# Kernel optimization log

Measured on AMD Instinct MI355X. Metric: run time of the kernel, lower is better.

## Reference

```python
"""Two-layer interleaved hybrid streaming-encoder trunk (chunk-causal, CHUNK = 64).

Layer i uses token mixer (i mod 2): layer 0 = multi-scale retention (RetNet,
chunkwise-recurrent form), layer 1 = Mamba-2 SSD mixer (grouped B/C, causal
depthwise conv, SiLU gate, chunked scan). Every layer is followed by a dense
squared-ReLU MLP. Every sub-layer uses sandwich RMSNorm:
    h = h + RMSNorm_post(sublayer(RMSNorm_pre(h))).

Inputs : x (BATCH, SEQ, D_MODEL) float32 plus per-layer parameters (stacked on a
         leading layer axis per parameter family).
Output : (BATCH, SEQ, D_MODEL).
"""
import math
import jax, jax.numpy as jnp
from jax import lax

D_MODEL = 2048
BATCH = 2
SEQ = 8192
DEPTH = 2

CHUNK = 64
N_MIXERS = 2
N_RET_LAYERS = (DEPTH + 1) // 2
N_SSD_LAYERS = DEPTH // 2
RMS_EPS = 1e-6

RET_HEAD_DK = 256
RET_HEADS = D_MODEL // RET_HEAD_DK
RET_QK = RET_HEADS * RET_HEAD_DK
RET_HEAD_DV = 2 * RET_HEAD_DK
RET_V = RET_HEADS * RET_HEAD_DV
RET_IN = 2 * RET_QK + 2 * RET_V
ROPE_BASE = 10000.0
GN_EPS = 1e-5

SSD_EXPAND = 2
SSD_D_INNER = SSD_EXPAND * D_MODEL
SSD_HEADDIM = 64
SSD_HEADS = SSD_D_INNER // SSD_HEADDIM
SSD_GROUPS = 8
SSD_HEADS_PER_GROUP = SSD_HEADS // SSD_GROUPS
SSD_STATE = 128
SSD_CONV_W = 4
SSD_CONV_DIM = SSD_D_INNER + 2 * SSD_GROUPS * SSD_STATE
SSD_IN = SSD_D_INNER + SSD_CONV_DIM + SSD_HEADS
SSD_NORM_GROUPS = SSD_GROUPS

D_FF = 4 * D_MODEL


def rms_norm(x, w):
    xf = x.astype(jnp.float32)
    y = xf * lax.rsqrt(jnp.mean(xf * xf, axis=-1, keepdims=True) + RMS_EPS)
    return (y * w.astype(jnp.float32)).astype(x.dtype)


def to_chunks(t):
    b, s = t.shape[:2]
    return jnp.moveaxis(t.reshape(b, s // CHUNK, CHUNK, *t.shape[2:]), 1, 0)


def from_chunks(t):
    t = jnp.moveaxis(t, 0, 1)
    return t.reshape(t.shape[0], t.shape[1] * t.shape[2], *t.shape[3:])


def rotary(t, pos):
    half = t.shape[-1] // 2
    inv_freq = ROPE_BASE ** (-jnp.arange(half, dtype=jnp.float32) / half)
    ang = pos.astype(jnp.float32)[:, None] * inv_freq[None, :]
    cos = jnp.cos(ang)[None, :, None, :]
    sin = jnp.sin(ang)[None, :, None, :]
    t1, t2 = t[..., :half], t[..., half:]
    return jnp.concatenate([t1 * cos - t2 * sin, t1 * sin + t2 * cos], axis=-1)


def retention_mixer(u, w_in, gn_w, w_out):
    """Multi-scale retention, chunkwise-recurrent, chunk-causal.
    Within a chunk: decay gamma^|n-m| (whole chunk visible); across chunks the
    standard RetNet recurrence R_i = gamma^B R_{i-1} + K^T (V * zeta)."""
    b, s, _ = u.shape
    f32 = jnp.float32
    proj = u @ w_in
    q, k, v, g = jnp.split(proj, [RET_QK, 2 * RET_QK, 2 * RET_QK + RET_V], axis=-1)
    pos = jnp.arange(s)
    q = rotary(q.astype(f32).reshape(b, s, RET_HEADS, RET_HEAD_DK), pos)
    k = rotary(k.astype(f32).reshape(b, s, RET_HEADS, RET_HEAD_DK), pos) * (RET_HEAD_DK ** -0.5)
    v = v.astype(f32).reshape(b, s, RET_HEADS, RET_HEAD_DV)

    log_gamma = jnp.log1p(-jnp.exp2(-5.0 - jnp.arange(RET_HEADS, dtype=f32)))
    idx = jnp.arange(CHUNK, dtype=f32)
    dist = jnp.abs(idx[:, None] - idx[None, :])
    dmat = jnp.exp(dist[None] * log_gamma[:, None, None])
    xi = jnp.exp((idx[:, None] + 1.0) * log_gamma[None, :])
    zeta = jnp.exp((CHUNK - 1.0 - idx)[:, None] * log_gamma[None, :])
    chunk_decay = jnp.exp(CHUNK * log_gamma)

    def step(state, inp):
        qc, kc, vc = inp
        scores = jnp.einsum('blhd,bmhd->bhlm', qc, kc) * dmat[None]
        inner = jnp.einsum('bhlm,bmhv->blhv', scores, vc)
        cross = jnp.einsum('blhd,bhdv->blhv', qc, state) * xi[None, :, :, None]
        state = state * chunk_decay[None, :, None, None] + jnp.einsum(
            'bmhd,bmhv->bhdv', kc * zeta[None, :, :, None], vc)
        return state, inner + cross

    state0 = jnp.zeros((b, RET_HEADS, RET_HEAD_DK, RET_HEAD_DV), f32)
    _, o = lax.scan(step, state0, (to_chunks(q), to_chunks(k), to_chunks(v)))
    o = from_chunks(o)
    mu = jnp.mean(o, axis=-1, keepdims=True)
    var = jnp.mean(jnp.square(o - mu), axis=-1, keepdims=True)
    o = ((o - mu) * lax.rsqrt(var + GN_EPS)).reshape(b, s, RET_V) * gn_w.astype(f32)
    y = jax.nn.silu(g.astype(f32)) * o
    return y.astype(u.dtype) @ w_out


def causal_depthwise_conv(t, w, bias):
    s = t.shape[1]
    width = w.shape[0]
    tp = jnp.pad(t, ((0, 0), (width - 1, 0), (0, 0)))
    out = bias[None, None, :]
    for tap in range(width):
        out = out + tp[:, tap:tap + s, :] * w[tap][None, None, :]
    return out


def ssd_mixer(u, w_in, conv_w, conv_b, dt_bias, a_log, d_skip, norm_w, w_out):
    """Mamba-2 SSD mixer with grouped B/C, chunked scan over CHUNK-frame chunks."""
    b, s, _ = u.shape
    f32 = jnp.float32
    G, R, P, N = SSD_GROUPS, SSD_HEADS_PER_GROUP, SSD_HEADDIM, SSD_STATE
    proj = u @ w_in
    z, xbc, dt = jnp.split(proj, [SSD_D_INNER, SSD_D_INNER + SSD_CONV_DIM], axis=-1)
    xbc = jax.nn.silu(causal_depthwise_conv(xbc, conv_w, conv_b))
    xs, bm, cm = jnp.split(xbc, [SSD_D_INNER, SSD_D_INNER + G * N], axis=-1)
    xs = xs.astype(f32).reshape(b, s, G, R, P)
    bm = bm.astype(f32).reshape(b, s, G, N)
    cm = cm.astype(f32).reshape(b, s, G, N)
    dt = jax.nn.softplus(dt.astype(f32) + dt_bias.astype(f32)).reshape(b, s, G, R)
    a = -jnp.exp(a_log.astype(f32)).reshape(G, R)
    da = dt * a[None, None]
    xdt = xs * dt[..., None]
    tril = jnp.tril(jnp.ones((CHUNK, CHUNK), dtype=bool))

    def step(state, inp):
        xc, ac, bc, cc = inp
        acum = jnp.cumsum(ac, axis=1)
        seg = acum[:, :, None] - acum[:, None, :]
        lmat = jnp.exp(jnp.where(tril[None, :, :, None, None], seg, -jnp.inf))
        cb = jnp.einsum('blgn,bsgn->blsg', cc, bc)
        y_diag = jnp.einsum('blsgr,bsgrp->blgrp', cb[..., None] * lmat, xc)
        y_off = jnp.einsum('blgn,bgrpn->blgrp', cc, state) * jnp.exp(acum)[..., None]
        decay_to_end = jnp.exp(acum[:, -1:] - acum)
        state = state * jnp.exp(acum[:, -1])[..., None, None] + jnp.einsum(
            'bsgn,bsgrp->bgrpn', bc, xc * decay_to_end[..., None])
        return state, y_diag + y_off

    state0 = jnp.zeros((b, G, R, P, N), f32)
    _, ys = lax.scan(step, state0, (to_chunks(xdt), to_chunks(da), to_chunks(bm), to_chunks(cm)))
    y = from_chunks(ys) + d_skip.astype(f32).reshape(G, R)[None, None, :, :, None] * xs
    y = y.reshape(b, s, SSD_D_INNER) * jax.nn.silu(z.astype(f32))
    yg = y.reshape(b, s, SSD_NORM_GROUPS, SSD_D_INNER // SSD_NORM_GROUPS)
    yg = yg * lax.rsqrt(jnp.mean(yg * yg, axis=-1, keepdims=True) + RMS_EPS)
    y = yg.reshape(b, s, SSD_D_INNER) * norm_w.astype(f32)
    return y.astype(u.dtype) @ w_out


def sq_relu_mlp(u, w_up, w_down):
    h = jax.nn.relu(u @ w_up)
    return (h * h) @ w_down


def setup_inputs(seed: int = 0) -> dict:
    key = jax.random.key(seed)
    ks = jax.random.split(key, 20)
    f32 = jnp.float32

    def nrm(k, shape, scale):
        return jax.random.normal(k, shape, f32) * scale

    def gain(k, shape):
        return 1.0 + 0.05 * jax.random.normal(k, shape, f32)

    x = jax.random.normal(ks[0], (BATCH, SEQ, D_MODEL), f32)
    norm_mix_pre = gain(ks[1], (DEPTH, D_MODEL))
    norm_mix_post = gain(ks[2], (DEPTH, D_MODEL))
    norm_ffn_pre = gain(ks[3], (DEPTH, D_MODEL))
    norm_ffn_post = gain(ks[4], (DEPTH, D_MODEL))

    ret_w_in = nrm(ks[5], (N_RET_LAYERS, D_MODEL, RET_IN), D_MODEL ** -0.5)
    ret_gn_w = gain(ks[6], (N_RET_LAYERS, RET_V))
    ret_w_out = nrm(ks[7], (N_RET_LAYERS, RET_V, D_MODEL), RET_V ** -0.5)

    ssd_w_in = nrm(ks[8], (N_SSD_LAYERS, D_MODEL, SSD_IN), D_MODEL ** -0.5)
    ssd_conv_w = nrm(ks[9], (N_SSD_LAYERS, SSD_CONV_W, SSD_CONV_DIM), SSD_CONV_W ** -0.5)
    ssd_conv_b = nrm(ks[10], (N_SSD_LAYERS, SSD_CONV_DIM), 0.02)
    dt0 = jnp.exp(jax.random.uniform(ks[11], (N_SSD_LAYERS, SSD_HEADS), f32,
                                     math.log(1e-3), math.log(1e-1)))
    ssd_dt_bias = dt0 + jnp.log(-jnp.expm1(-dt0))
    ssd_a_log = jnp.log(jax.random.uniform(ks[12], (N_SSD_LAYERS, SSD_HEADS), f32, 1.0, 16.0))
    ssd_d = gain(ks[13], (N_SSD_LAYERS, SSD_HEADS))
    ssd_norm_w = gain(ks[14], (N_SSD_LAYERS, SSD_D_INNER))
    ssd_w_out = nrm(ks[15], (N_SSD_LAYERS, SSD_D_INNER, D_MODEL), SSD_D_INNER ** -0.5)

    mlp_w_up = nrm(ks[16], (DEPTH, D_MODEL, D_FF), D_MODEL ** -0.5)
    mlp_w_down = nrm(ks[17], (DEPTH, D_FF, D_MODEL), D_FF ** -0.5)

    return {"x": x,
            "norm_mix_pre": norm_mix_pre, "norm_mix_post": norm_mix_post,
            "norm_ffn_pre": norm_ffn_pre, "norm_ffn_post": norm_ffn_post,
            "ret_w_in": ret_w_in, "ret_gn_w": ret_gn_w, "ret_w_out": ret_w_out,
            "ssd_w_in": ssd_w_in, "ssd_conv_w": ssd_conv_w, "ssd_conv_b": ssd_conv_b,
            "ssd_dt_bias": ssd_dt_bias, "ssd_a_log": ssd_a_log, "ssd_d": ssd_d,
            "ssd_norm_w": ssd_norm_w, "ssd_w_out": ssd_w_out,
            "mlp_w_up": mlp_w_up, "mlp_w_down": mlp_w_down}


def reference(x, norm_mix_pre, norm_mix_post, norm_ffn_pre, norm_ffn_post,
              ret_w_in, ret_gn_w, ret_w_out,
              ssd_w_in, ssd_conv_w, ssd_conv_b, ssd_dt_bias, ssd_a_log, ssd_d,
              ssd_norm_w, ssd_w_out, mlp_w_up, mlp_w_down):
    h = x
    for i in range(DEPTH):
        j = i // N_MIXERS
        u = rms_norm(h, norm_mix_pre[i])
        if i % N_MIXERS == 0:
            m = retention_mixer(u, ret_w_in[j], ret_gn_w[j], ret_w_out[j])
        else:
            m = ssd_mixer(u, ssd_w_in[j], ssd_conv_w[j], ssd_conv_b[j], ssd_dt_bias[j],
                          ssd_a_log[j], ssd_d[j], ssd_norm_w[j], ssd_w_out[j])
        h = h + rms_norm(m, norm_mix_post[i])
        u = rms_norm(h, norm_ffn_pre[i])
        h = h + rms_norm(sq_relu_mlp(u, mlp_w_up[i], mlp_w_down[i]), norm_ffn_post[i])
    return h
```

## Files before the change

kernel.hip:

```cpp
#include <hip/hip_runtime.h>
#include <hip/hip_cooperative_groups.h>
#include <cstdio>
namespace cg = cooperative_groups;

#define LAS __attribute__((address_space(3)))
typedef unsigned short bf16_t;
typedef short bf16x8 __attribute__((ext_vector_type(8)));
typedef short s16x4 __attribute__((ext_vector_type(4)));
typedef float f32x4 __attribute__((ext_vector_type(4)));
typedef float f32x2 __attribute__((ext_vector_type(2)));
typedef unsigned u32x4 __attribute__((ext_vector_type(4)));
typedef unsigned u32x2 __attribute__((ext_vector_type(2)));

constexpr int T = 16384, DM = 2048, SEQ = 8192;
constexpr int RIN = 12288;
constexpr int SIN = 10304, SINP = 10496;
constexpr int DFF = 8192;
constexpr int NTHREADS = 512;
constexpr int LDS_BYTES = 131072;

constexpr size_t OFF_WA = 0;
constexpr size_t OFF_WB = 50331648;
constexpr size_t OFF_ACT = OFF_WB + 33554432;
constexpr size_t ACT_BYTES = 402653184;
// ... 113 lines not shown
#define PG8_STAGE(bufoff, gbase, voff) do { _Pragma("unroll") for (int _i = 0; _i < 2; ++_i) \
        __builtin_amdgcn_global_load_lds((const unsigned*)((const char*)(gbase) + (voff)[_i]), (LAS unsigned*)(lds + (bufoff) + ldsw + _i * 8192), 16, 0, 0); } while (0)
#define PG8_LDA(dst, b, h) do { _Pragma("unroll") for (int m = 0; m < 4; ++m) _Pragma("unroll") for (int k = 0; k < 2; ++k) dst[m][k] = *(const LAS bf16x8*)(lds + PG8_SA(b, h) + aoff + m * 2048 + k * 1024); } while (0)
#define PG8_LDB(dst, b, h) do { _Pragma("unroll") for (int n = 0; n < 2; ++n) _Pragma("unroll") for (int k = 0; k < 2; ++k) dst[n][k] = *(const LAS bf16x8*)(lds + PG8_SB(b, h) + boff + n * 2048 + k * 1024); } while (0)
#define PG8_MMA(ai, bj, At, Bt) do { __builtin_amdgcn_s_setprio(1); _Pragma("unroll") for (int m = 0; m < 4; ++m) _Pragma("unroll") for (int n = 0; n < 2; ++n) _Pragma("unroll") for (int k = 0; k < 2; ++k) \
        acc[ai][bj][m][n] = __builtin_amdgcn_mfma_f32_16x16x32_bf16(Bt[n][k], At[m][k], acc[ai][bj][m][n], 0, 0, 0); __builtin_amdgcn_s_setprio(0); } while (0)
#define PG8_WAIT_V(n) asm volatile("s_waitcnt vmcnt(" #n ")" ::: "memory")
#define PG8_WAIT_L(n) asm volatile("s_waitcnt lgkmcnt(" #n ")" ::: "memory")
#define PG8_BAR __builtin_amdgcn_s_barrier()
#define PG8_SCHED __builtin_amdgcn_sched_barrier(0)
    Unit cur, nxt; int ui = 0;
    if (!S.next(0, cur)) return;
    f32x4 acc[2][2][4][2];
#pragma unroll
    for (int a = 0; a < 2; ++a)
#pragma unroll
        for (int b = 0; b < 2; ++b)
#pragma unroll
            for (int m = 0; m < 4; ++m)
#pragma unroll
                for (int n = 0; n < 2; ++n) acc[a][b][m][n] = (f32x4){0.f, 0.f, 0.f, 0.f};
    bf16x8 At[4][2], B0[2][2], B1[2][2];
    const char* cA = (const char*)g.A + (size_t)cur.pm * tstepA; const char* cB = (const char*)g.Bt + (size_t)cur.pn * tstepB;
    PG8_STAGE(PG8_SB(0, 0), cB, voffB); PG8_STAGE(PG8_SA(0, 0), cA, voffA); PG8_STAGE(PG8_SB(0, 1), cB + hstepB, voffB); PG8_STAGE(PG8_SA(0, 1), cA + hstepA, voffA);
    if (wr == 1) PG8_BAR;
    PG8_WAIT_V(4); PG8_BAR;
    PG8_STAGE(PG8_SB(1, 0), cB + kstep, voffB); PG8_STAGE(PG8_SA(1, 0), cA + kstep, voffA); PG8_STAGE(PG8_SB(1, 1), cB + hstepB + kstep, voffB);
    PG8_WAIT_V(6); PG8_BAR;
    for (;;) {
        const bool has_next = S.next(ui + 1, nxt);
        const char* nA = has_next ? (const char*)g.A + (size_t)nxt.pm * tstepA : cA; const char* nB = has_next ? (const char*)g.Bt + (size_t)nxt.pn * tstepB : cB;
        for (int t = 0; t < nt; t += 2) {
            const bool last = (t == nt - 2);
            const char* a1 = cA + (size_t)(t + 1) * kstep;
            const char* a2 = last ? nA : cA + (size_t)(t + 2) * kstep; const char* b2 = last ? nB : cB + (size_t)(t + 2) * kstep;
            const char* a3 = a2 + kstep; const char* b3 = b2 + kstep;
            PG8_LDB(B0, 0, 0); PG8_SCHED; PG8_LDA(At, 0, 0); PG8_STAGE(PG8_SA(1, 1), a1 + hstepA, voffA);
            PG8_WAIT_L(8); PG8_BAR; PG8_WAIT_L(0); PG8_MMA(0, 0, At, B0); PG8_BAR; PG8_SCHED;
            PG8_LDB(B1, 0, 1); PG8_STAGE(PG8_SB(0, 0), b2, voffB);
            PG8_BAR; PG8_WAIT_L(0); PG8_MMA(0, 1, At, B1); PG8_BAR;
            PG8_LDA(At, 0, 1); PG8_STAGE(PG8_SA(0, 0), a2, voffA);
            PG8_BAR; PG8_WAIT_L(0); PG8_MMA(1, 0, At, B0); PG8_BAR; PG8_SCHED;
            PG8_STAGE(PG8_SB(0, 1), b2 + hstepB, voffB);
            PG8_WAIT_V(6); PG8_BAR; PG8_MMA(1, 1, At, B1); PG8_BAR;
            PG8_LDB(B0, 1, 0); PG8_SCHED; PG8_LDA(At, 1, 0); PG8_STAGE(PG8_SA(0, 1), a2 + hstepA, voffA);
            PG8_WAIT_L(8); PG8_BAR; PG8_WAIT_L(0); PG8_MMA(0, 0, At, B0); PG8_BAR; PG8_SCHED;
            PG8_LDB(B1, 1, 1); PG8_STAGE(PG8_SB(1, 0), b3, voffB);
            PG8_BAR; PG8_WAIT_L(0); PG8_MMA(0, 1, At, B1); PG8_BAR;
            PG8_LDA(At, 1, 1); PG8_STAGE(PG8_SA(1, 0), a3, voffA);
            PG8_BAR; PG8_WAIT_L(0); PG8_MMA(1, 0, At, B0); PG8_BAR; PG8_SCHED;
            PG8_STAGE(PG8_SB(1, 1), b3 + hstepB, voffB);
            PG8_WAIT_V(6); PG8_BAR; PG8_MMA(1, 1, At, B1); PG8_BAR;
        }
        epilogue<KIND>(g, acc, cur, wr, wc, fr, fq);
        if (!has_next) break;
#pragma unroll
        for (int a = 0; a < 2; ++a)
#pragma unroll
            for (int b = 0; b < 2; ++b)
#pragma unroll
                for (int m = 0; m < 4; ++m)
#pragma unroll
                    for (int n = 0; n < 2; ++n) acc[a][b][m][n] = (f32x4){0.f, 0.f, 0.f, 0.f};
        cur = nxt; cA = nA; cB = nB; ++ui;
    }
    PG8_WAIT_V(0);
    if (wr == 0) PG8_BAR;
    PG8_BAR;
#undef PG8_SA
#undef PG8_SB
#undef PG8_STAGE
#undef PG8_LDA
#undef PG8_LDB
#undef PG8_MMA
#undef PG8_WAIT_V
#undef PG8_WAIT_L
#undef PG8_BAR
#undef PG8_SCHED
}
}

struct ConvDesc { const float* src; bf16_t* dst; int K, Nsrc, Ndst, permq; };
__device__ __forceinline__ void convert_w(const ConvDesc& c, LAS unsigned char* lds, int wg, int G) {
    LAS float* tl = (LAS float*)lds;
    const int tid = otid();
    const int nkt = c.K / 64, nnt = c.Ndst / 64;
    for (int u = wg; u < nkt * nnt; u += G) {
        const int nt = u % nnt, kt = u / nnt, k0 = kt * 64, n0 = nt * 64;
        {
            const int n = tid & 63, nn = n0 + n;
            int sc = nn;
            if (c.permq && nn < 4096) { const int cc = nn & 255; sc = (nn & ~255) + (cc & 1) * 128 + (cc >> 1); }
            const bool ok = nn < c.Nsrc;
            const float* sp = c.src + (size_t)k0 * c.Nsrc + sc;
#pragma unroll
            for (int i = 0; i < 8; ++i) { const int k = i * 8 + (tid >> 6); tl[k * 65 + n] = ok ? sp[(size_t)k * c.Nsrc] : 0.f; }
        }
        __syncthreads();
        {
            const int n = tid >> 3, kb = tid & 7;
            float f[8];
#pragma unroll
            for (int e = 0; e < 8; ++e) f[e] = tl[(kb * 8 + e) * 65 + n];
            u32x4 w; w.x = pk2(f[0], f[1]); w.y = pk2(f[2], f[3]); w.z = pk2(f[4], f[5]); w.w = pk2(f[6], f[7]);
            *(u32x4*)(c.dst + (size_t)(n0 + n) * c.K + k0 + kb * 8) = w;
        }
        __syncthreads();
    }
}

struct NormDesc { int mode; const float* m; const float* hres; float* hout; const float* wpost; const float* wpre; bf16_t* ub; };
__device__ __forceinline__ void norm_pass(const NormDesc& d, int wg, int G) {
    const int tid_ = otid(); const int wave = tid_ >> 6, lane = tid_ & 63;
    for (int row = wg * 8 + wave; row < T; row += G * 8) {
        const size_t ro = (size_t)row * DM;
        f32x4 v[8]; float ss = 0.f;
#pragma unroll
        for (int i = 0; i < 8; ++i) { v[i] = *(const f32x4*)(d.m + ro + (i * 64 + lane) * 4); ss += v[i][0] * v[i][0] + v[i][1] * v[i][1] + v[i][2] * v[i][2] + v[i][3] * v[i][3]; }
        ss = wave_sum(ss);
        const float r = rsqrtf(ss * (1.0f / DM) + 1e-6f);
        if (d.mode == 0) {
#pragma unroll
            for (int i = 0; i < 8; ++i) { const int c = (i * 64 + lane) * 4; const f32x4 w = *(const f32x4*)(d.wpre + c);
                u32x2 o; o.x = pk2(v[i][0] * r * w[0], v[i][1] * r * w[1]); o.y = pk2(v[i][2] * r * w[2], v[i][3] * r * w[3]);
                *(u32x2*)(d.ub + ro + c) = o; }
        } else {
            float s2 = 0.f;
#pragma unroll
            for (int i = 0; i < 8; ++i) { const int c = (i * 64 + lane) * 4; const f32x4 w = *(const f32x4*)(d.wpost + c); const f32x4 h = *(const f32x4*)(d.hres + ro + c);
                f32x4 o; o[0] = h[0] + v[i][0] * r * w[0]; o[1] = h[1] + v[i][1] * r * w[1]; o[2] = h[2] + v[i][2] * r * w[2]; o[3] = h[3] + v[i][3] * r * w[3];
                v[i] = o; s2 += o[0] * o[0] + o[1] * o[1] + o[2] * o[2] + o[3] * o[3];
                *(f32x4*)(d.hout + ro + c) = o; }
            if (d.mode == 1) {
                s2 = wave_sum(s2);
                const float r2 = rsqrtf(s2 * (1.0f / DM) + 1e-6f);
#pragma unroll
                for (int i = 0; i < 8; ++i) { const int c = (i * 64 + lane) * 4; const f32x4 w = *(const f32x4*)(d.wpre + c);
                    u32x2 o; o.x = pk2(v[i][0] * r2 * w[0], v[i][1] * r2 * w[1]); o.y = pk2(v[i][2] * r2 * w[2], v[i][3] * r2 * w[3]);
                    *(u32x2*)(d.ub + ro + c) = o; }
            }
        }
    }
}

__device__ __forceinline__ void rot_table(float* rot, int wg, int G) {
    for (int e = wg * NTHREADS + otid(); e < SEQ * 128; e += G * NTHREADS) {
        const int pos = e >> 7, jf = e & 127;
        const float inv = exp2f(-(float)jf * (13.287712379549449f / 128.0f));
        const float ang = (float)pos * inv;
        const double a = (double)ang; const double k = rint(a * 0.15915494309189535); const float rf = (float)(a - k * 6.283185307179586);
        f32x2 cs; cs.x = cosf(rf); cs.y = sinf(rf);
        *(f32x2*)(rot + 2 * (size_t)e) = cs;
    }
}

__device__ __forceinline__ void ret_scan(bf16_t* proj, LAS unsigned char* lds, int wg, int G) {
    const int tid = otid(), lane = tid & 63, wid = __builtin_amdgcn_readfirstlane(tid >> 6), fr = lane & 15, fq = lane >> 4;
    constexpr int QS = 528, VS = 80, PS = 144;
    LAS unsigned char* Qs = lds; LAS unsigned char* Ks = lds + 33792; LAS unsigned char* Vs = lds + 67584; LAS unsigned char* Vz = lds + 72704;
    LAS unsigned char* Ps = lds + 77824; LAS unsigned char* St = lds + 87040;
    const int lm = wid >> 1, c2 = wid & 1;
    for (int unit = wg; unit < 256; unit += G) {
        const int xc = unit & 7, ii = unit >> 3, bh = xc * 2 + (ii >> 4), vs = ii & 15, b = bh >> 3, h = bh & 7;
        const float lg = log1pf(-exp2f(-5.0f - (float)h));
        float dm[2][4], xi[4];
#pragma unroll
        for (int j = 0; j < 4; ++j) { const int l = lm * 16 + fq * 4 + j; xi[j] = expf((float)(l + 1) * lg);
#pragma unroll
            for (int t = 0; t < 2; ++t) { const int m = (c2 * 2 + t) * 16 + fr; const int dd = l > m ? l - m : m - l; dm[t][j] = expf((float)dd * lg); } }
        const float cdecay = expf(64.0f * lg);
        const int vrow = (tid & 255) >> 2, vch = tid & 3;
        const float zeta = expf((float)(63 - vrow) * lg);
        f32x4 accS[2][2];
#pragma unroll
        for (int a = 0; a < 2; ++a)
#pragma unroll
            for (int c = 0; c < 2; ++c) accS[a][c] = (f32x4){0.f, 0.f, 0.f, 0.f};
        for (int i = tid; i < 16896 / 4; i += NTHREADS) ((LAS unsigned*)St)[i] = 0u;
        const bf16_t* qb = proj + (size_t)(b * SEQ) * RIN + h * 256;
        const bf16_t* kb = qb + 2048;
        bf16_t* vb = proj + (size_t)(b * SEQ) * RIN + 4096 + h * 512 + vs * 32;
        u32x4 rq[4], rk[4], rv;
#pragma unroll
        for (int i = 0; i < 4; ++i) { const int idx = i * 512 + tid, row = idx >> 5, ch = idx & 31; rq[i] = *(const u32x4*)(qb + (size_t)row * RIN + ch * 8); rk[i] = *(const u32x4*)(kb + (size_t)row * RIN + ch * 8); }
        rv = (u32x4){0u, 0u, 0u, 0u};
        if (tid < 256) rv = *(const u32x4*)(vb + (size_t)vrow * RIN + vch * 8);
        for (int c = 0; c < 128; ++c) {
#pragma unroll
            for (int i = 0; i < 4; ++i) { const int idx = i * 512 + tid, row = idx >> 5, ch = idx & 31; *(LAS u32x4*)(Qs + row * QS + ch * 16) = rq[i]; *(LAS u32x4*)(Ks + row * QS + ch * 16) = rk[i]; }
            if (tid < 256) {
                *(LAS u32x4*)(Vs + vrow * VS + vch * 16) = rv;
                u32x4 z; z.x = pk2(bflo(rv.x) * zeta, bfhi(rv.x) * zeta); z.y = pk2(bflo(rv.y) * zeta, bfhi(rv.y) * zeta);
                z.z = pk2(bflo(rv.z) * zeta, bfhi(rv.z) * zeta); z.w = pk2(bflo(rv.w) * zeta, bfhi(rv.w) * zeta);
                *(LAS u32x4*)(Vz + vrow * VS + vch * 16) = z;
            }
            __syncthreads();
            if (c + 1 < 128) {
                const size_t ro = (size_t)(c + 1) * 64 * RIN;
#pragma unroll
                for (int i = 0; i < 4; ++i) { const int idx = i * 512 + tid, row = idx >> 5, ch = idx & 31; rq[i] = *(const u32x4*)(qb + ro + (size_t)row * RIN + ch * 8); rk[i] = *(const u32x4*)(kb + ro + (size_t)row * RIN + ch * 8); }
                if (tid < 256) rv = *(const u32x4*)(vb + ro + (size_t)vrow * RIN + vch * 8);
            }
            f32x4 aP0 = {0.f, 0.f, 0.f, 0.f}, aP1 = {0.f, 0.f, 0.f, 0.f}, aX = {0.f, 0.f, 0.f, 0.f};
#pragma unroll
            for (int ks = 0; ks < 8; ++ks) {
                const bf16x8 a = *(const LAS bf16x8*)(Qs + (lm * 16 + fr) * QS + ks * 64 + fq * 16);
                const bf16x8 b0 = *(const LAS bf16x8*)(Ks + ((c2 * 2 + 0) * 16 + fr) * QS + ks * 64 + fq * 16);
                const bf16x8 b1 = *(const LAS bf16x8*)(Ks + ((c2 * 2 + 1) * 16 + fr) * QS + ks * 64 + fq * 16);
                const bf16x8 bs = *(const LAS bf16x8*)(St + (c2 * 16 + fr) * QS + ks * 64 + fq * 16);
                aP0 = __builtin_amdgcn_mfma_f32_16x16x32_bf16(a, b0, aP0, 0, 0, 0);
                aP1 = __builtin_amdgcn_mfma_f32_16x16x32_bf16(a, b1, aP1, 0, 0, 0);
                aX = __builtin_amdgcn_mfma_f32_16x16x32_bf16(a, bs, aX, 0, 0, 0);
            }
#pragma unroll
            for (int j = 0; j < 4; ++j) { const int l = lm * 16 + fq * 4 + j;
                *(LAS bf16_t*)(Ps + l * PS + ((c2 * 2 + 0) * 16 + fr) * 2) = (bf16_t)f2bf(aP0[j] * dm[0][j]);
                *(LAS bf16_t*)(Ps + l * PS + ((c2 * 2 + 1) * 16 + fr) * 2) = (bf16_t)f2bf(aP1[j] * dm[1][j]); }
            __syncthreads();
            f32x4 aI = {0.f, 0.f, 0.f, 0.f};
#pragma unroll
            for (int ks = 0; ks < 2; ++ks) {
                const bf16x8 a = *(const LAS bf16x8*)(Ps + (lm * 16 + fr) * PS + ks * 64 + fq * 16);
                const bf16x8 bv = tr_frag(Vs, VS, ks * 32, c2 * 16, lane);
// ... 168 lines not shown
                const bf16x8 b1 = *(const LAS bf16x8*)(Bs + ((c2 * 2 + 1) * 16 + fr) * CS + ks * 64 + fq * 16);
                const bf16x8 bs = *(const LAS bf16x8*)(Sts + (c2 * 16 + fr) * CS + ks * 64 + fq * 16);
                aW0 = __builtin_amdgcn_mfma_f32_16x16x32_bf16(a, b0, aW0, 0, 0, 0);
                aW1 = __builtin_amdgcn_mfma_f32_16x16x32_bf16(a, b1, aW1, 0, 0, 0);
                aY = __builtin_amdgcn_mfma_f32_16x16x32_bf16(a, bs, aY, 0, 0, 0);
            }
#pragma unroll
            for (int j = 0; j < 4; ++j) { const int l = lm * 16 + fq * 4 + j;
                const int s0 = (c2 * 2 + 0) * 16 + fr, s1 = (c2 * 2 + 1) * 16 + fr;
                const float w0 = (l >= s0) ? aW0[j] * expf(al[j] - as_[0]) * ds_[0] : 0.f;
                const float w1 = (l >= s1) ? aW1[j] * expf(al[j] - as_[1]) * ds_[1] : 0.f;
                *(LAS bf16_t*)(Ws + l * WS + s0 * 2) = (bf16_t)f2bf(w0);
                *(LAS bf16_t*)(Ws + l * WS + s1 * 2) = (bf16_t)f2bf(w1); }
            __syncthreads();
            f32x4 aD = {0.f, 0.f, 0.f, 0.f};
#pragma unroll
            for (int ks = 0; ks < 2; ++ks) {
                const bf16x8 a = *(const LAS bf16x8*)(Ws + (lm * 16 + fr) * WS + ks * 64 + fq * 16);
                const bf16x8 bx = tr_frag(Xs, XS, ks * 32, c2 * 16, lane);
                aD = __builtin_amdgcn_mfma_f32_16x16x32_bf16(a, bx, aD, 0, 0, 0);
            }
            {
                const int pc = c2 * 16 + fr;
                bf16_t* ob = xb + (size_t)(c * 64) * SINP + pc;
#pragma unroll
                for (int j = 0; j < 4; ++j) { const int l = lm * 16 + fq * 4 + j;
                    const float xv = bf2f(*(const LAS bf16_t*)(Xs + l * XS + pc * 2)), zv = bf2f(*(const LAS bf16_t*)(Zs + l * XS + pc * 2));
                    const float y = aD[j] + aY[j] * expf(al[j]) + dsk * xv;
                    ob[(size_t)l * SINP] = (bf16_t)f2bf(y * silu(zv)); }
            }
            const float sdec = expf(atot);
            accT[0] *= sdec; accT[1] *= sdec;
#pragma unroll
            for (int ks = 0; ks < 2; ++ks) {
                const bf16x8 an_ = tr_frag(Bs, CS, ks * 32, wid * 16, lane);
                const bf16x8 bp0 = tr_frag(Xw, XS, ks * 32, 0, lane);
                const bf16x8 bp1 = tr_frag(Xw, XS, ks * 32, 16, lane);
                accT[0] = __builtin_amdgcn_mfma_f32_16x16x32_bf16(an_, bp0, accT[0], 0, 0, 0);
                accT[1] = __builtin_amdgcn_mfma_f32_16x16x32_bf16(an_, bp1, accT[1], 0, 0, 0);
            }
#pragma unroll
            for (int pi = 0; pi < 2; ++pi) {
                u32x2 w; w.x = pk2(accT[pi][0], accT[pi][1]); w.y = pk2(accT[pi][2], accT[pi][3]);
                *(LAS u32x2*)(Sts + (pi * 16 + fr) * CS + (wid * 16 + fq * 4) * 2) = w;
            }
            __syncthreads();
        }
    }
}

__device__ __forceinline__ void ssd_norm(bf16_t* proj, const float* nw, int wg, int G) {
    const int tid_ = otid(); const int wave = tid_ >> 6, lane = tid_ & 63;
    for (int pair = wg * 8 + wave; pair < T * 8; pair += G * 8) {
        const int t = pair >> 3, gr = pair & 7;
        bf16_t* yp = proj + (size_t)t * SINP + 4096 + gr * 512 + lane * 8;
        const u32x4 yv = *(const u32x4*)yp;
        float y[8] = {bflo(yv.x), bfhi(yv.x), bflo(yv.y), bfhi(yv.y), bflo(yv.z), bfhi(yv.z), bflo(yv.w), bfhi(yv.w)};
        float q = 0.f;
#pragma unroll
        for (int e = 0; e < 8; ++e) q += y[e] * y[e];
        const float r = rsqrtf(wave_sum(q) * (1.0f / 512.0f) + 1e-6f);
        const f32x4 w0 = *(const f32x4*)(nw + gr * 512 + lane * 8), w1 = *(const f32x4*)(nw + gr * 512 + lane * 8 + 4);
        u32x4 w; w.x = pk2(y[0] * r * w0[0], y[1] * r * w0[1]); w.y = pk2(y[2] * r * w0[2], y[3] * r * w0[3]);
        w.z = pk2(y[4] * r * w1[0], y[5] * r * w1[1]); w.w = pk2(y[6] * r * w1[2], y[7] * r * w1[3]);
        *(u32x4*)yp = w;
    }
}

struct Params {
    const float* x; const float* nmp; const float* nmq; const float* nfp; const float* nfq;
    const float* ret_w_in; const float* ret_gn_w; const float* ret_w_out;
    const float* ssd_w_in; const float* conv_w; const float* conv_b; const float* dt_bias; const float* a_log; const float* d_skip; const float* ssd_norm_w; const float* ssd_w_out;
    const float* w_up; const float* w_down;
    float* out; unsigned char* ws;
};


__global__ void __launch_bounds__(NTHREADS, 2) mega(Params p) {
    extern __shared__ __attribute__((aligned(16))) unsigned char lds_raw[];
    LAS unsigned char* lds = (LAS unsigned char*)lds_raw;
    cg::grid_group grid = cg::this_grid();
    const int G = gridDim.x, wg = blockIdx.x;
    bf16_t* WA = (bf16_t*)(p.ws + OFF_WA); bf16_t* WB = (bf16_t*)(p.ws + OFF_WB);
    bf16_t* ACT = (bf16_t*)(p.ws + OFF_ACT); bf16_t* U_ACT = (bf16_t*)(p.ws + OFF_ACT + HID_BYTES); float* F_ACT = (float*)(p.ws + OFF_ACT + HID_BYTES);
    bf16_t* U_R2 = (bf16_t*)(p.ws + OFF_R2); float* MF_R2 = (float*)(p.ws + OFF_R2);
    float* ROT = (float*)(p.ws + OFF_ROT); bf16_t* HALO = (bf16_t*)(p.ws + OFF_HALO); float* DTV = (float*)(p.ws + OFF_DTV);

#define GEMM(KIND, ...) do { const pg8::Gemm gd = pg8::Gemm{__VA_ARGS__}; pg8::StaticOrder S; S.init(gd.M, gd.N, G, wg); pg8::gemm_phase<KIND>(lds, gd, S); grid.sync(); } while (0)
    norm_pass(NormDesc{0, p.x, nullptr, nullptr, nullptr, p.nmp, U_R2}, wg, G);
    convert_w(ConvDesc{p.ret_w_in, WA, 2048, RIN, RIN, 1}, lds, wg, G);
    convert_w(ConvDesc{p.ret_w_out, WB, 4096, 2048, 2048, 0}, lds, wg, G);
    rot_table(ROT, wg, G);
    grid.sync();
    GEMM(3, U_R2, WA, T, RIN, 2048, 2048, 3, ACT, RIN, ROT);
    ret_scan(ACT, lds, wg, G); grid.sync();
    ret_gn(ACT, p.ret_gn_w, wg, G); grid.sync();
    GEMM(0, ACT + 8192, WB, T, 2048, 4096, RIN, 0, MF_R2, 2048, nullptr);
    norm_pass(NormDesc{1, MF_R2, p.x, p.out, p.nmq, p.nfp, U_ACT}, wg, G);
    convert_w(ConvDesc{p.w_up, WA, 2048, DFF, DFF, 0}, lds, wg, G);
    convert_w(ConvDesc{p.w_down, WB, DFF, 2048, 2048, 0}, lds, wg, G);
    grid.sync();
    GEMM(2, U_ACT, WA, T, DFF, 2048, 2048, 2, ACT, DFF, nullptr);
    GEMM(0, ACT, WB, T, 2048, DFF, DFF, 0, F_ACT, 2048, nullptr);
    norm_pass(NormDesc{1, F_ACT, p.out, p.out, p.nfq, p.nmp + DM, U_R2}, wg, G);
    convert_w(ConvDesc{p.ssd_w_in, WA, 2048, SIN, SINP, 0}, lds, wg, G);
    convert_w(ConvDesc{p.ssd_w_out, WB, 4096, 2048, 2048, 0}, lds, wg, G);
    grid.sync();
    GEMM(1, U_R2, WA, T, SINP, 2048, 2048, 1, ACT, SINP, nullptr);
    ssd_pre(ACT, HALO, DTV, p.dt_bias, wg, G); grid.sync();
    ssd_conv(ACT, HALO, p.conv_w, p.conv_b, wg, G); grid.sync();
    ssd_scan(ACT, DTV, p.a_log, p.d_skip, lds, wg, G); grid.sync();
    ssd_norm(ACT, p.ssd_norm_w, wg, G); grid.sync();
    GEMM(0, ACT + 4096, WB, T, 2048, 4096, SINP, 0, MF_R2, 2048, nullptr);
    norm_pass(NormDesc{1, MF_R2, p.out, p.out, p.nmq + DM, p.nfp + DM, U_ACT}, wg, G);
    convert_w(ConvDesc{p.w_up + (size_t)2048 * DFF, WA, 2048, DFF, DFF, 0}, lds, wg, G);
    convert_w(ConvDesc{p.w_down + (size_t)DFF * 2048, WB, DFF, 2048, 2048, 0}, lds, wg, G);
    grid.sync();
    GEMM(2, U_ACT, WA, T, DFF, 2048, 2048, 2, ACT, DFF, nullptr);
    GEMM(0, ACT, WB, T, 2048, DFF, DFF, 0, F_ACT, 2048, nullptr);
    norm_pass(NormDesc{2, F_ACT, p.out, p.out, p.nfq + DM, nullptr, nullptr}, wg, G);
#undef GEMM
}

extern "C" void kernel_launch(void* const* d_in, const int* in_sizes, int n_in, void* d_out, int out_size, void* d_ws, size_t ws_size, hipStream_t stream) {
    static int grid_blocks = 0;
    if (!grid_blocks) {
        int dev = 0, cus = 0, per_cu = 0;
        hipGetDevice(&dev);
        hipDeviceGetAttribute(&cus, hipDeviceAttributeMultiprocessorCount, dev);
        hipFuncSetAttribute((const void*)mega, hipFuncAttributeMaxDynamicSharedMemorySize, LDS_BYTES);
        hipOccupancyMaxActiveBlocksPerMultiprocessor(&per_cu, (const void*)mega, NTHREADS, LDS_BYTES);
        if (per_cu < 1) per_cu = 1;
        grid_blocks = cus * per_cu;
        if (ws_size < WS_END) { fprintf(stderr, "kernel_launch: workspace too small: %zu < %zu\n", ws_size, (size_t)WS_END); grid_blocks = -1; }
    }
    if (grid_blocks < 0) return;
    Params p{};
    p.x = (const float*)d_in[0]; p.nmp = (const float*)d_in[1]; p.nmq = (const float*)d_in[2]; p.nfp = (const float*)d_in[3]; p.nfq = (const float*)d_in[4];
    p.ret_w_in = (const float*)d_in[5]; p.ret_gn_w = (const float*)d_in[6]; p.ret_w_out = (const float*)d_in[7];
    p.ssd_w_in = (const float*)d_in[8]; p.conv_w = (const float*)d_in[9]; p.conv_b = (const float*)d_in[10]; p.dt_bias = (const float*)d_in[11];
    p.a_log = (const float*)d_in[12]; p.d_skip = (const float*)d_in[13]; p.ssd_norm_w = (const float*)d_in[14]; p.ssd_w_out = (const float*)d_in[15];
    p.w_up = (const float*)d_in[16]; p.w_down = (const float*)d_in[17];
    p.out = (float*)d_out; p.ws = (unsigned char*)d_ws;
    void* args[] = {&p};
    hipError_t e = hipLaunchCooperativeKernel((const void*)mega, dim3(grid_blocks), dim3(NTHREADS), args, LDS_BYTES, stream);
    if (e != hipSuccess) fprintf(stderr, "cooperative launch failed: %s (grid %d)\n", hipGetErrorString(e), grid_blocks);
}
```

Before: 5.660 ms.

## Emit bf16 GEMM outputs for post-norm inputs and vectorize weight conversion

The projection and down-projection GEMMs that feed the sandwich norms now write bf16 (epilogue kind 1) instead of fp32, and norm_pass reads bf16 for those inputs, which halves their write and read traffic. norm_pass is also restructured to handle 8 elements per lane with 16-byte stores. convert_w is rewritten to use 128-column tiles with float4 global loads, packing to bf16 before the LDS transpose, and to prefetch the next tile into registers. The bf16 rounding of the sublayer output before the post-norm loses some precision.

```diff
diff --git a/kernel.hip b/kernel.hip
--- a/kernel.hip
+++ b/kernel.hip
@@ -219,63 +219,79 @@
 
 struct ConvDesc { const float* src; bf16_t* dst; int K, Nsrc, Ndst, permq; };
 __device__ __forceinline__ void convert_w(const ConvDesc& c, LAS unsigned char* lds, int wg, int G) {
-    LAS float* tl = (LAS float*)lds;
     const int tid = otid();
-    const int nkt = c.K / 64, nnt = c.Ndst / 64;
-    for (int u = wg; u < nkt * nnt; u += G) {
-        const int nt = u % nnt, kt = u / nnt, k0 = kt * 64, n0 = nt * 64;
-        {
-            const int n = tid & 63, nn = n0 + n;
-            int sc = nn;
-            if (c.permq && nn < 4096) { const int cc = nn & 255; sc = (nn & ~255) + (cc & 1) * 128 + (cc >> 1); }
-            const bool ok = nn < c.Nsrc;
-            const float* sp = c.src + (size_t)k0 * c.Nsrc + sc;
-#pragma unroll
-            for (int i = 0; i < 8; ++i) { const int k = i * 8 + (tid >> 6); tl[k * 65 + n] = ok ? sp[(size_t)k * c.Nsrc] : 0.f; }
-        }
+    constexpr int RS = 144;
+    const int nnt = c.Ndst / 128, ntile = (c.K / 64) * nnt;
+    const int c4 = tid & 31, kq = tid >> 5;
+    f32x4 r[4];
+#define CW_LOAD(u_) do { const int nt_ = (u_) % nnt, kt_ = (u_) / nnt; const int col_ = nt_ * 128 + c4 * 4; \
+        const float* sp_ = c.src + (size_t)(kt_ * 64 + kq * 4) * c.Nsrc + col_; const bool ok_ = col_ < c.Nsrc; \
+        _Pragma("unroll") for (int i_ = 0; i_ < 4; ++i_) r[i_] = ok_ ? *(const f32x4*)(sp_ + (size_t)i_ * c.Nsrc) : (f32x4){0.f, 0.f, 0.f, 0.f}; } while (0)
+    int u = wg;
+    if (u < ntile) CW_LOAD(u);
+    while (u < ntile) {
+#pragma unroll
+        for (int e = 0; e < 4; ++e) { u32x2 w; w.x = pk2(r[0][e], r[1][e]); w.y = pk2(r[2][e], r[3][e]); *(LAS u32x2*)(lds + (c4 * 4 + e) * RS + kq * 8) = w; }
+        const int un = u + G;
+        if (un < ntile) CW_LOAD(un);
         __syncthreads();
         {
-            const int n = tid >> 3, kb = tid & 7;
-            float f[8];
-#pragma unroll
-            for (int e = 0; e < 8; ++e) f[e] = tl[(kb * 8 + e) * 65 + n];
-            u32x4 w; w.x = pk2(f[0], f[1]); w.y = pk2(f[2], f[3]); w.z = pk2(f[4], f[5]); w.w = pk2(f[6], f[7]);
-            *(u32x4*)(c.dst + (size_t)(n0 + n) * c.K + k0 + kb * 8) = w;
+            const int nt = u % nnt, kt = u / nnt, n0 = nt * 128;
+            const bool pm = c.permq && n0 < 4096;
+#pragma unroll
+            for (int i = 0; i < 2; ++i) { const int idx = i * 512 + tid, row = idx >> 3, kb = idx & 7;
+                const u32x4 v = *(const LAS u32x4*)(lds + row * RS + kb * 16);
+                const int drow = pm ? ((n0 & ~255) + 2 * row + ((n0 >> 7) & 1)) : (n0 + row);
+                *(u32x4*)(c.dst + (size_t)drow * c.K + kt * 64 + kb * 8) = v; }
         }
         __syncthreads();
-    }
-}
-
-struct NormDesc { int mode; const float* m; const float* hres; float* hout; const float* wpost; const float* wpre; bf16_t* ub; };
+        u = un;
+    }
+#undef CW_LOAD
+}
+
+struct NormDesc { int mode; const void* m; const float* hres; float* hout; const float* wpost; const float* wpre; bf16_t* ub; };
 __device__ __forceinline__ void norm_pass(const NormDesc& d, int wg, int G) {
     const int tid_ = otid(); const int wave = tid_ >> 6, lane = tid_ & 63;
     for (int row = wg * 8 + wave; row < T; row += G * 8) {
         const size_t ro = (size_t)row * DM;
-        f32x4 v[8]; float ss = 0.f;
-#pragma unroll
-        for (int i = 0; i < 8; ++i) { v[i] = *(const f32x4*)(d.m + ro + (i * 64 + lane) * 4); ss += v[i][0] * v[i][0] + v[i][1] * v[i][1] + v[i][2] * v[i][2] + v[i][3] * v[i][3]; }
+        float v[4][8]; float ss = 0.f;
+        if (d.mode == 0) {
+#pragma unroll
+            for (int i = 0; i < 4; ++i) { const int c = (i * 64 + lane) * 8; const f32x4 a = *(const f32x4*)((const float*)d.m + ro + c), b = *(const f32x4*)((const float*)d.m + ro + c + 4);
+#pragma unroll
+                for (int e = 0; e < 4; ++e) { v[i][e] = a[e]; v[i][4 + e] = b[e]; } }
+        } else {
+#pragma unroll
+            for (int i = 0; i < 4; ++i) { const int c = (i * 64 + lane) * 8; const u32x4 a = *(const u32x4*)((const bf16_t*)d.m + ro + c);
+                v[i][0] = bflo(a.x); v[i][1] = bfhi(a.x); v[i][2] = bflo(a.y); v[i][3] = bfhi(a.y); v[i][4] = bflo(a.z); v[i][5] = bfhi(a.z); v[i][6] = bflo(a.w); v[i][7] = bfhi(a.w); }
+        }
+#pragma unroll
+        for (int i = 0; i < 4; ++i)
+#pragma unroll
+            for (int e = 0; e < 8; ++e) ss += v[i][e] * v[i][e];
         ss = wave_sum(ss);
         const float r = rsqrtf(ss * (1.0f / DM) + 1e-6f);
-        if (d.mode == 0) {
-#pragma unroll
-            for (int i = 0; i < 8; ++i) { const int c = (i * 64 + lane) * 4; const f32x4 w = *(const f32x4*)(d.wpre + c);
-                u32x2 o; o.x = pk2(v[i][0] * r * w[0], v[i][1] * r * w[1]); o.y = pk2(v[i][2] * r * w[2], v[i][3] * r * w[3]);
-                *(u32x2*)(d.ub + ro + c) = o; }
-        } else {
+        float r2 = r;
+        if (d.mode != 0) {
             float s2 = 0.f;
 #pragma unroll
-            for (int i = 0; i < 8; ++i) { const int c = (i * 64 + lane) * 4; const f32x4 w = *(const f32x4*)(d.wpost + c); const f32x4 h = *(const f32x4*)(d.hres + ro + c);
-                f32x4 o; o[0] = h[0] + v[i][0] * r * w[0]; o[1] = h[1] + v[i][1] * r * w[1]; o[2] = h[2] + v[i][2] * r * w[2]; o[3] = h[3] + v[i][3] * r * w[3];
-                v[i] = o; s2 += o[0] * o[0] + o[1] * o[1] + o[2] * o[2] + o[3] * o[3];
-                *(f32x4*)(d.hout + ro + c) = o; }
-            if (d.mode == 1) {
-                s2 = wave_sum(s2);
-                const float r2 = rsqrtf(s2 * (1.0f / DM) + 1e-6f);
-#pragma unroll
-                for (int i = 0; i < 8; ++i) { const int c = (i * 64 + lane) * 4; const f32x4 w = *(const f32x4*)(d.wpre + c);
-                    u32x2 o; o.x = pk2(v[i][0] * r2 * w[0], v[i][1] * r2 * w[1]); o.y = pk2(v[i][2] * r2 * w[2], v[i][3] * r2 * w[3]);
-                    *(u32x2*)(d.ub + ro + c) = o; }
-            }
+            for (int i = 0; i < 4; ++i) { const int c = (i * 64 + lane) * 8;
+                const f32x4 w0 = *(const f32x4*)(d.wpost + c), w1 = *(const f32x4*)(d.wpost + c + 4);
+                const f32x4 h0 = *(const f32x4*)(d.hres + ro + c), h1 = *(const f32x4*)(d.hres + ro + c + 4);
+                f32x4 o0, o1;
+#pragma unroll
+                for (int e = 0; e < 4; ++e) { o0[e] = h0[e] + v[i][e] * r * w0[e]; o1[e] = h1[e] + v[i][4 + e] * r * w1[e]; v[i][e] = o0[e]; v[i][4 + e] = o1[e]; s2 += o0[e] * o0[e] + o1[e] * o1[e]; }
+                *(f32x4*)(d.hout + ro + c) = o0; *(f32x4*)(d.hout + ro + c + 4) = o1; }
+            if (d.mode == 1) { s2 = wave_sum(s2); r2 = rsqrtf(s2 * (1.0f / DM) + 1e-6f); }
+        }
+        if (d.mode != 2) {
+#pragma unroll
+            for (int i = 0; i < 4; ++i) { const int c = (i * 64 + lane) * 8;
+                const f32x4 w0 = *(const f32x4*)(d.wpre + c), w1 = *(const f32x4*)(d.wpre + c + 4);
+                u32x4 o; o.x = pk2(v[i][0] * r2 * w0[0], v[i][1] * r2 * w0[1]); o.y = pk2(v[i][2] * r2 * w0[2], v[i][3] * r2 * w0[3]);
+                o.z = pk2(v[i][4] * r2 * w1[0], v[i][5] * r2 * w1[1]); o.w = pk2(v[i][6] * r2 * w1[2], v[i][7] * r2 * w1[3]);
+                *(u32x4*)(d.ub + ro + c) = o; }
         }
     }
 }
@@ -610,8 +626,8 @@
     cg::grid_group grid = cg::this_grid();
     const int G = gridDim.x, wg = blockIdx.x;
     bf16_t* WA = (bf16_t*)(p.ws + OFF_WA); bf16_t* WB = (bf16_t*)(p.ws + OFF_WB);
-    bf16_t* ACT = (bf16_t*)(p.ws + OFF_ACT); bf16_t* U_ACT = (bf16_t*)(p.ws + OFF_ACT + HID_BYTES); float* F_ACT = (float*)(p.ws + OFF_ACT + HID_BYTES);
-    bf16_t* U_R2 = (bf16_t*)(p.ws + OFF_R2); float* MF_R2 = (float*)(p.ws + OFF_R2);
+    bf16_t* ACT = (bf16_t*)(p.ws + OFF_ACT); bf16_t* U_ACT = (bf16_t*)(p.ws + OFF_ACT + HID_BYTES); bf16_t* F_ACT = (bf16_t*)(p.ws + OFF_ACT + HID_BYTES);
+    bf16_t* U_R2 = (bf16_t*)(p.ws + OFF_R2); bf16_t* MF_R2 = (bf16_t*)(p.ws + OFF_R2);
     float* ROT = (float*)(p.ws + OFF_ROT); bf16_t* HALO = (bf16_t*)(p.ws + OFF_HALO); float* DTV = (float*)(p.ws + OFF_DTV);
 
 #define GEMM(KIND, ...) do { const pg8::Gemm gd = pg8::Gemm{__VA_ARGS__}; pg8::StaticOrder S; S.init(gd.M, gd.N, G, wg); pg8::gemm_phase<KIND>(lds, gd, S); grid.sync(); } while (0)
@@ -623,13 +639,13 @@
     GEMM(3, U_R2, WA, T, RIN, 2048, 2048, 3, ACT, RIN, ROT);
     ret_scan(ACT, lds, wg, G); grid.sync();
     ret_gn(ACT, p.ret_gn_w, wg, G); grid.sync();
-    GEMM(0, ACT + 8192, WB, T, 2048, 4096, RIN, 0, MF_R2, 2048, nullptr);
+    GEMM(1, ACT + 8192, WB, T, 2048, 4096, RIN, 1, MF_R2, 2048, nullptr);
     norm_pass(NormDesc{1, MF_R2, p.x, p.out, p.nmq, p.nfp, U_ACT}, wg, G);
     convert_w(ConvDesc{p.w_up, WA, 2048, DFF, DFF, 0}, lds, wg, G);
     convert_w(ConvDesc{p.w_down, WB, DFF, 2048, 2048, 0}, lds, wg, G);
     grid.sync();
     GEMM(2, U_ACT, WA, T, DFF, 2048, 2048, 2, ACT, DFF, nullptr);
-    GEMM(0, ACT, WB, T, 2048, DFF, DFF, 0, F_ACT, 2048, nullptr);
+    GEMM(1, ACT, WB, T, 2048, DFF, DFF, 1, F_ACT, 2048, nullptr);
     norm_pass(NormDesc{1, F_ACT, p.out, p.out, p.nfq, p.nmp + DM, U_R2}, wg, G);
     convert_w(ConvDesc{p.ssd_w_in, WA, 2048, SIN, SINP, 0}, lds, wg, G);
     convert_w(ConvDesc{p.ssd_w_out, WB, 4096, 2048, 2048, 0}, lds, wg, G);
@@ -639,13 +655,13 @@
     ssd_conv(ACT, HALO, p.conv_w, p.conv_b, wg, G); grid.sync();
     ssd_scan(ACT, DTV, p.a_log, p.d_skip, lds, wg, G); grid.sync();
     ssd_norm(ACT, p.ssd_norm_w, wg, G); grid.sync();
-    GEMM(0, ACT + 4096, WB, T, 2048, 4096, SINP, 0, MF_R2, 2048, nullptr);
+    GEMM(1, ACT + 4096, WB, T, 2048, 4096, SINP, 1, MF_R2, 2048, nullptr);
     norm_pass(NormDesc{1, MF_R2, p.out, p.out, p.nmq + DM, p.nfp + DM, U_ACT}, wg, G);
     convert_w(ConvDesc{p.w_up + (size_t)2048 * DFF, WA, 2048, DFF, DFF, 0}, lds, wg, G);
     convert_w(ConvDesc{p.w_down + (size_t)DFF * 2048, WB, DFF, 2048, 2048, 0}, lds, wg, G);
     grid.sync();
     GEMM(2, U_ACT, WA, T, DFF, 2048, 2048, 2, ACT, DFF, nullptr);
-    GEMM(0, ACT, WB, T, 2048, DFF, DFF, 0, F_ACT, 2048, nullptr);
+    GEMM(1, ACT, WB, T, 2048, DFF, DFF, 1, F_ACT, 2048, nullptr);
     norm_pass(NormDesc{2, F_ACT, p.out, p.out, p.nfq + DM, nullptr, nullptr}, wg, G);
 #undef GEMM
 }
```

New measurement: 5.460 ms. -3.5%, faster.
